# Kernel optimization log

Measured on AMD Instinct MI355X. Metric: run time of the kernel, lower is better.

## Reference

```python
"""Hybrid YOCO-style decoder trunk: retention layers (A) followed by dilated sliding-window attention layers (B) that share one K/V.

Inputs:  x   (BATCH, SEQ, D_MODEL) residual stream
         mem (BATCH, 256, D_MODEL) fixed memory tokens
Output:  (BATCH, SEQ, D_MODEL)
Layers 0..N_A-1: RMSNorm -> one combined in-projection -> [multi-scale retention (chunkwise recurrent) | memory cross-attention],
  each branch multiplied by its own SiLU gate path, concatenated, one out-projection, residual add.
After the last A layer: RMSNorm + one projection -> K/V for the three dilation groups, shared by every B layer.
Layers N_A..DEPTH-1: RMSNorm -> one combined in-projection -> [dilated attention, three (window, dilation) head groups merged
  by their softmax denominators | memory cross-attention], SiLU gates, concatenation, one out-projection, residual add.
Final RMSNorm.
"""
import math
import jax, jax.numpy as jnp
from jax import lax

D_MODEL = 2048
BATCH = 4
SEQ = 4096
DEPTH = 4

N_A = DEPTH // 2
N_B = DEPTH - N_A
MEM_LEN = 256
RET_HEADS = 8
RET_DK = D_MODEL // 16
RET_DV = 2 * RET_DK
RET_CHUNK = 128
RET_THETA_BASE = 10000.0
DIL_CONFIG = ((128, 1), (512, 4), (2048, 16))
DIL_HEADS = 16
DIL_DH = D_MODEL // 16
DIL_BLOCK = 128
MEM_HEADS = 4
MEM_DH = D_MODEL // 8
EPS = 1e-6

RET_QK_W = RET_HEADS * RET_DK
RET_V_W = RET_HEADS * RET_DV
DIL_W = DIL_HEADS * DIL_DH
MEM_W = MEM_HEADS * MEM_DH
MIX_W_A = RET_V_W + MEM_W
MIX_W_B = DIL_W + MEM_W
IN_W_A = 2 * RET_QK_W + 2 * RET_V_W + 2 * MEM_W
IN_W_B = len(DIL_CONFIG) * DIL_W + DIL_W + 2 * MEM_W
KV_W = 2 * len(DIL_CONFIG) * DIL_W


def split_cols(a, widths):
    idx, acc = [], 0
    for w in widths[:-1]:
        acc += w
        idx.append(acc)
    return jnp.split(a, idx, axis=-1)


def rmsnorm(x, g):
    xf = x.astype(jnp.float32)
    y = xf * lax.rsqrt(jnp.mean(xf * xf, axis=-1, keepdims=True) + EPS) * g.astype(jnp.float32)
    return y.astype(x.dtype)


def rotary(t):
    S, half = t.shape[1], t.shape[-1] // 2
    inv = 1.0 / (RET_THETA_BASE ** jnp.linspace(0.0, 1.0, half, dtype=jnp.float32))
    ang = jnp.arange(S, dtype=jnp.float32)[:, None] * inv[None, :]
    cos = jnp.cos(ang)[None, :, None, :]
    sin = jnp.sin(ang)[None, :, None, :]
    tf = t.astype(jnp.float32)
    t1, t2 = tf[..., :half], tf[..., half:]
    return jnp.concatenate([t1 * cos - t2 * sin, t1 * sin + t2 * cos], axis=-1)


def retention(q, k, v):
    B, S, H, Dk = q.shape
    Dv = v.shape[-1]
    C = math.gcd(S, RET_CHUNK)
    N = S // C
    log_g = jnp.log1p(-(2.0 ** (-5.0 - jnp.arange(H, dtype=jnp.float32))))
    qc = q.reshape(B, N, C, H, Dk)
    kc = k.reshape(B, N, C, H, Dk)
    vc = v.astype(jnp.float32).reshape(B, N, C, H, Dv)
    pos = jnp.arange(C, dtype=jnp.float32)
    rel = pos[:, None] - pos[None, :]
    decay_in = jnp.where(rel >= 0, jnp.exp(jnp.maximum(rel, 0.0)[None] * log_g[:, None, None]), 0.0)
    xi = jnp.exp((pos[None, :] + 1.0) * log_g[:, None])
    zeta = jnp.exp((C - 1.0 - pos[None, :]) * log_g[:, None])
    g_chunk = jnp.exp(C * log_g)
    s = jnp.einsum('bnqhd,bnkhd->bnhqk', qc, kc) * decay_in[None, None]
    o_in = jnp.einsum('bnhqk,bnkhe->bnqhe', s, vc)
    U = jnp.einsum('bnkhd,hk,bnkhe->bnhde', kc, zeta, vc)

    def step(R, U_n):
        return g_chunk[None, :, None, None] * R + U_n, R

    _, R_prev = lax.scan(step, jnp.zeros_like(U[:, 0]), jnp.moveaxis(U, 1, 0))
    cross = jnp.einsum('bnqhd,nbhde->bnqhe', qc, R_prev) * xi.T[None, None, :, :, None]
    return (o_in + cross).reshape(B, S, H, Dv)


def memory_branch(mq, gate, mem_n, w_mem_kv):
    B, S, _ = mq.shape
    M = mem_n.shape[1]
    mk, mv = split_cols(mem_n @ w_mem_kv, [MEM_W, MEM_W])
    q = mq.reshape(B, S, MEM_HEADS, MEM_DH)
    k = mk.reshape(B, M, MEM_HEADS, MEM_DH)
    v = mv.reshape(B, M, MEM_HEADS, MEM_DH)
    s = jnp.einsum('bshd,bmhd->bhsm', q, k).astype(jnp.float32) * (MEM_DH ** -0.5)
    p = jax.nn.softmax(s, axis=-1)
    o = jnp.einsum('bhsm,bmhd->bshd', p.astype(v.dtype), v).reshape(B, S, MEM_W)
    return o * jax.nn.silu(gate)


def dilated_group(q, k, v, dil, span):
    B, S, H, D = q.shape
    n = S // dil
    Qb = math.gcd(n, DIL_BLOCK)
    nb = n // Qb

    def to_res(t):
        return t.reshape(B, n, dil, H, D).transpose(0, 2, 1, 3, 4)

    qr = to_res(q).reshape(B, dil, nb, Qb, H, D)
    pad = ((0, 0), (0, 0), (span, 0), (0, 0), (0, 0))
    kr = jnp.pad(to_res(k), pad)
    vr = jnp.pad(to_res(v), pad)
    idx = jnp.arange(nb)[:, None] * Qb + jnp.arange(Qb + span)[None, :]
    kb = kr[:, :, idx]
    vb = vr[:, :, idx]
    dist = jnp.arange(Qb)[:, None] + span - jnp.arange(Qb + span)[None, :]
    band = (dist >= 0) & (dist <= span)
    mask = band[None] & ((idx - span)[:, None, :] >= 0)
    s = jnp.einsum('bgnqhd,bgnkhd->bgnhqk', qr, kb).astype(jnp.float32) * (D ** -0.5)
    s = jnp.where(mask[None, None, :, None], s, -1e30)
    m = jnp.max(s, axis=-1, keepdims=True)
    p = jnp.exp(s - m)
    l = jnp.sum(p, axis=-1)
    o = jnp.einsum('bgnhqk,bgnkhd->bgnqhd', p, vb.astype(jnp.float32))
    o = o / jnp.transpose(l, (0, 1, 2, 4, 3))[..., None]
    lse = jnp.transpose(m[..., 0] + jnp.log(l), (0, 1, 2, 4, 3))
    o = o.reshape(B, dil, n, H, D).transpose(0, 2, 1, 3, 4).reshape(B, S, H, D)
    lse = lse.reshape(B, dil, n, H).transpose(0, 2, 1, 3).reshape(B, S, H)
    return o, lse


def retention_layer(x, g, w_in, w_mem_kv, w_out, mem_n):
    B, S, _ = x.shape
    h = rmsnorm(x, g)
    q, k, v, gate_r, mq, gate_m = split_cols(h @ w_in, [RET_QK_W, RET_QK_W, RET_V_W, RET_V_W, MEM_W, MEM_W])
    q = rotary(q.reshape(B, S, RET_HEADS, RET_DK))
    k = rotary(k.reshape(B, S, RET_HEADS, RET_DK)) * (RET_DK ** -0.5)
    o = retention(q, k, v.reshape(B, S, RET_HEADS, RET_DV))
    o = o * lax.rsqrt(jnp.mean(o * o, axis=-1, keepdims=True) + EPS)
    o_ret = o.reshape(B, S, RET_V_W).astype(x.dtype) * jax.nn.silu(gate_r)
    o_mem = memory_branch(mq, gate_m, mem_n, w_mem_kv)
    return x + jnp.concatenate([o_ret, o_mem], axis=-1) @ w_out


def shared_kv(x, g, w_kv):
    B, S, _ = x.shape
    parts = split_cols(rmsnorm(x, g) @ w_kv, [DIL_W] * (2 * len(DIL_CONFIG)))
    return [t.reshape(B, S, DIL_HEADS, DIL_DH) for t in parts]


def dilated_layer(x, g, w_in, w_mem_kv, w_out, mem_n, kv):
    B, S, _ = x.shape
    h = rmsnorm(x, g)
    n_g = len(DIL_CONFIG)
    parts = split_cols(h @ w_in, [DIL_W] * n_g + [DIL_W, MEM_W, MEM_W])
    gate_d, mq, gate_m = parts[n_g], parts[n_g + 1], parts[n_g + 2]
    outs, lses = [], []
    for gi, (window, dil) in enumerate(DIL_CONFIG):
        q = parts[gi].reshape(B, S, DIL_HEADS, DIL_DH)
        o, lse = dilated_group(q, kv[2 * gi], kv[2 * gi + 1], dil, window // dil)
        outs.append(o)
        lses.append(lse)
    alpha = jax.nn.softmax(jnp.stack(lses, axis=0), axis=0)
    o = jnp.sum(alpha[..., None] * jnp.stack(outs, axis=0), axis=0)
    o_dil = o.reshape(B, S, DIL_W).astype(x.dtype) * jax.nn.silu(gate_d)
    o_mem = memory_branch(mq, gate_m, mem_n, w_mem_kv)
    return x + jnp.concatenate([o_dil, o_mem], axis=-1) @ w_out


def setup_inputs(seed: int = 0) -> dict:
    key = jax.random.key(seed)
    ks = jax.random.split(key, 14)
    f32 = jnp.float32

    def w(k, shape, fan_in):
        return jax.random.normal(k, shape, f32) * (fan_in ** -0.5)

    def gain(k, shape):
        return 1.0 + 0.02 * jax.random.normal(k, shape, f32)

    return {
        "x": jax.random.normal(ks[0], (BATCH, SEQ, D_MODEL), f32),
        "mem": jax.random.normal(ks[1], (BATCH, MEM_LEN, D_MODEL), f32),
        "norm_a": gain(ks[2], (N_A, D_MODEL)),
        "w_in_a": w(ks[3], (N_A, D_MODEL, IN_W_A), D_MODEL),
        "w_out_a": w(ks[4], (N_A, MIX_W_A, D_MODEL), MIX_W_A),
        "norm_b": gain(ks[5], (N_B, D_MODEL)),
        "w_in_b": w(ks[6], (N_B, D_MODEL, IN_W_B), D_MODEL),
        "w_out_b": w(ks[7], (N_B, MIX_W_B, D_MODEL), MIX_W_B),
        "w_mem_kv": w(ks[8], (DEPTH, D_MODEL, 2 * MEM_W), D_MODEL),
        "mem_norm_g": gain(ks[9], (D_MODEL,)),
        "kv_norm_g": gain(ks[10], (D_MODEL,)),
        "w_kv": w(ks[11], (D_MODEL, KV_W), D_MODEL),
        "final_norm_g": gain(ks[12], (D_MODEL,)),
    }


def reference(x, mem, norm_a, w_in_a, w_out_a, norm_b, w_in_b, w_out_b, w_mem_kv, mem_norm_g, kv_norm_g, w_kv, final_norm_g):
    mem_n = rmsnorm(mem, mem_norm_g)
    kv = None
    for layer in range(DEPTH):
        if layer < N_A:
            x = retention_layer(x, norm_a[layer], w_in_a[layer], w_mem_kv[layer], w_out_a[layer], mem_n)
            if layer == N_A - 1:
                kv = shared_kv(x, kv_norm_g, w_kv)
        else:
            j = layer - N_A
            x = dilated_layer(x, norm_b[j], w_in_b[j], w_mem_kv[layer], w_out_b[j], mem_n, kv)
    return rmsnorm(x, final_norm_g)
```

## Files before the change

### kernel.hip

```cpp
#include <hip/hip_runtime.h>
#include <hip/hip_cooperative_groups.h>
#include <cstdio>
#include <cstdint>
namespace cg = cooperative_groups;

#ifndef MK_SPLIT
#define MK_SPLIT 0
#endif

#ifndef PROBE_GEMM
#define PROBE_GEMM 0
#endif
#ifndef PROBE_RET
#define PROBE_RET 0
#endif
#ifndef PROBE_ATTN
#define PROBE_ATTN 0
#endif
#define LAS __attribute__((address_space(3)))
#define DI __device__ __forceinline__
typedef unsigned short bf16_t;
typedef short bf16x8 __attribute__((ext_vector_type(8)));
typedef short s16x4 __attribute__((ext_vector_type(4)));
typedef float f32x4 __attribute__((ext_vector_type(4)));
// ... 7 lines not shown
constexpr int LDS_BYTES = 144 * 1024;
constexpr float EPS = 1e-6f;
constexpr float LOG2E = 1.4426950408889634f, LN2 = 0.6931471805599453f;

constexpr size_t MiB = 1048576;
constexpr size_t WS_KV   = 0;
constexpr size_t WS_PROJA = 0;
constexpr size_t WS_MIXA = 256 * MiB;
constexpr size_t WS_WMEMT = 352 * MiB;
constexpr size_t WS_P    = 384 * MiB;
constexpr size_t WS_HA   = 384 * MiB;
constexpr size_t WS_RPREV = 448 * MiB;
constexpr size_t WS_WKVT = 448 * MiB;
constexpr size_t WS_MEMN = 512 * MiB;
constexpr size_t WS_HB   = 544 * MiB;
constexpr size_t WS_WIN  = 576 * MiB;
constexpr size_t WS_WOUT = 616 * MiB;
constexpr size_t WS_MEMKV = 628 * MiB;
constexpr size_t WS_COS  = 644 * MiB;
constexpr size_t WS_SIN  = 645 * MiB;
constexpr size_t WS_LSE  = 646 * MiB;
constexpr size_t WS_BAR  = 648 * MiB;
constexpr size_t WS_END  = 648 * MiB + 16384;

DI unsigned pk2(float a, float b) { nbf16x2 v; v[0] = (__bf16)a; v[1] = (__bf16)b; return __builtin_bit_cast(unsigned, v); }
DI float bflo(unsigned u) { return __uint_as_float(u << 16); }
DI float bfhi(unsigned u) { return __uint_as_float(u & 0xffff0000u); }
DI float silu_f(float x) { return x / (1.f + __expf(-x)); }
DI int crow(int i, int h) { return (i & 3) + 8 * (i >> 2) + 4 * h; }
DI float wave_sum(float v) {
#pragma unroll
    for (int o = 32; o >= 1; o >>= 1) v += __shfl_xor(v, o);
    return v;
}
#define MFMA32(a, b, c) __builtin_amdgcn_mfma_f32_32x32x16_bf16((a), (b), (c), 0, 0, 0)
template <int S> DI bf16x8 pack8(const f32x16& x) {
    u32x4 p; p[0] = pk2(x[8 * S], x[8 * S + 1]); p[1] = pk2(x[8 * S + 2], x[8 * S + 3]); p[2] = pk2(x[8 * S + 4], x[8 * S + 5]); p[3] = pk2(x[8 * S + 6], x[8 * S + 7]);
    return __builtin_bit_cast(bf16x8, p);
}
DI bf16x8 tr_pair(LAS unsigned char* lo_p, LAS unsigned char* hi_p) {
    s16x4 lo = __builtin_amdgcn_ds_read_tr16_b64_v4i16((LAS s16x4*)lo_p);
    s16x4 hi = __builtin_amdgcn_ds_read_tr16_b64_v4i16((LAS s16x4*)hi_p);
    return __builtin_shufflevector(lo, hi, 0, 1, 2, 3, 4, 5, 6, 7);
}
DI f32x16 zero16() { f32x16 z; for (int i = 0; i < 16; ++i) z[i] = 0.f; return z; }

namespace pg8 {
constexpr int BM = 256, BK = 64, HALF = 128, HTB = HALF * BK * 2, STAGE_BYTES = 8 * HTB, NXCD = 8, WGM = 8;
DI int lds_byte(int r, int c) { const int st = (r >> 4) * 2 + (c >> 5), rr = r & 15, cc = c & 31, ob = rr * 64 + cc * 2; return st * 1024 + (ob ^ (((ob >> 9) & 1) << 5)); }
DI void stage_rc(int b, int& R, int& C) { const int st = b / 1024, sb = b % 1024, swz = sb ^ (((sb >> 9) & 1) << 5); R = (st >> 1) * 16 + swz / 64; C = (st & 1) * 32 + (swz % 64) / 2; }
DI int perm32(int rho) { const int n = rho >> 4, i = rho & 15; return 8 * (i >> 2) + 4 * n + (i & 3); }
struct Unit { int pm, pn; };
struct Gemm { const bf16_t* A; const bf16_t* Bt; int M, N, K, lda, dil; };
struct StaticOrder {
    int nM, nN, nwg, G, c;
    DI void init(int M, int N, int G_, int c_) { nM = M / BM; nN = N / BM; nwg = nM * nN; G = G_; c = c_; }
    DI bool next(int i, Unit& u) const {
        const long L = (long)i * G + c; if (L >= nwg) return false;
        int wgid = (int)L; { const int q = nwg / NXCD, r = nwg % NXCD, xcd = wgid % NXCD, off = wgid / NXCD; wgid = (xcd < r ? xcd * (q + 1) : r * (q + 1) + (xcd - r) * q) + off; }
        const int nig = WGM * nN, gid = wgid / nig, fm = gid * WGM, gsz = (nM - fm) < WGM ? (nM - fm) : WGM;
        u.pm = fm + ((wgid % nig) % gsz); u.pn = (wgid % nig) / gsz; return true;
    }
};
DI size_t arow0(int pm, int dil) {
    const int m0 = pm * BM; if (dil == 1) return (size_t)m0;
    const int b = m0 >> 12, rem = m0 & 4095, n = 4096 / dil, r = rem / n, i0 = rem % n;
    return (size_t)(b * 4096 + i0 * dil + r);
}
struct EpiBf16 {
    static constexpr bool PERM = true;
    bf16_t* O; int ldc; int hm; const float* ss; int dil;
    DI void operator()(const f32x4 (&acc)[2][2][4][2], const Unit& u, int wr, int wc, int fr, int fq) const {
        const int row0 = u.pm * BM + wr * 64 + fr, col0 = u.pn * BM + wc * 32 + 8 * fq;
#pragma unroll
        for (int ai = 0; ai < 2; ++ai)
#pragma unroll
            for (int m = 0; m < 4; ++m) { const int row = row0 + ai * HALF + m * 16;
#pragma unroll
                for (int bj = 0; bj < 2; ++bj) { const f32x4 v0 = acc[ai][bj][m][0], v1 = acc[ai][bj][m][1];
                    u32x4 w; w.x = pk2(v0[0], v0[1]); w.y = pk2(v0[2], v0[3]); w.z = pk2(v1[0], v1[1]); w.w = pk2(v1[2], v1[3]);
                    const int col = col0 + bj * HALF;
                    bf16_t* dst = hm ? O + ((size_t)(col >> 7) * T_TOK + row) * 128 + (col & 127) : O + (size_t)row * ldc + col;
                    *(u32x4*)dst = w; } }
    }
};
struct EpiRes {
    static constexpr bool PERM = true;
    const float* xin; float* xout;
    DI void operator()(const f32x4 (&acc)[2][2][4][2], const Unit& u, int wr, int wc, int fr, int fq) const {
        const int row0 = u.pm * BM + wr * 64 + fr, col0 = u.pn * BM + wc * 32 + 8 * fq;
#pragma unroll
        for (int ai = 0; ai < 2; ++ai)
#pragma unroll
            for (int m = 0; m < 4; ++m) { const size_t off = (size_t)(row0 + ai * HALF + m * 16) * DM + col0;
                f32x4 b[2][2];
#pragma unroll
                for (int bj = 0; bj < 2; ++bj)
#pragma unroll
                    for (int n = 0; n < 2; ++n) b[bj][n] = *(const f32x4*)(xin + off + bj * HALF + n * 4);
#pragma unroll
                for (int bj = 0; bj < 2; ++bj)
#pragma unroll
                    for (int n = 0; n < 2; ++n) *(f32x4*)(xout + off + bj * HALF + n * 4) = b[bj][n] + acc[ai][bj][m][n]; }
    }
};

template <class Epi>
DI void gemm_phase(LAS unsigned char* lds, const Gemm g, const StaticOrder& S, const Epi& E) {
    int tid = threadIdx.x;
    asm volatile("" : "+v"(tid)); __builtin_assume(tid >= 0 && tid < NT);
    const int wid = __builtin_amdgcn_readfirstlane(tid >> 6), lane = tid & 63, wr = wid >> 2, wc = wid & 3, fr = lane & 15, fq = lane >> 4;
    const int K = g.K, nt = K / BK;
    unsigned voffA[2], voffB[2];
#pragma unroll
    for (int i = 0; i < 2; ++i) { int R, C; stage_rc(tid * 16 + i * 8192, R, C); const int Rb = Epi::PERM ? ((R & ~31) + perm32(R & 31)) : R;
        voffA[i] = (unsigned)(R * g.dil * g.lda + C) * 2u; voffB[i] = (unsigned)(Rb * K + C) * 2u; }
    const size_t kstep = (size_t)(BK * 2);
    const size_t hstepA = (size_t)HALF * g.dil * g.lda * 2, hstepB = (size_t)HALF * K * 2, tstepB = 2 * hstepB;
// ... 516 lines not shown
            asm volatile("s_waitcnt vmcnt(0)" ::: "memory");
        } else {
            XB_SPIN(xb_ld(&bar[XB_XGEN(b.x)]) == gen, bar);
            __builtin_amdgcn_fence(__ATOMIC_ACQUIRE, "agent");
            asm volatile("s_waitcnt vmcnt(0)" ::: "memory");
        }
    }
    __syncthreads();
}


struct Params {
    const float *x, *mem, *norm_a, *w_in_a, *w_out_a, *norm_b, *w_in_b, *w_out_b, *w_mem_kv, *mem_norm_g, *kv_norm_g, *w_kv, *final_norm_g;
    float* out; unsigned char* ws; int ph_lo, ph_hi;
};
enum { K_PRO = 0, K_A_GEMM, K_A_STATE, K_A_RETOUT, K_A_OUT, K_A_NORM, K_KV, K_B_NORM, K_B_GEMM, K_B_ATTN, K_B_MERGE, K_B_OUT, K_FINAL };

struct TrJob { const float* W; int K, N, nsrc0, ncols; bf16_t* WT; int drow0; };
DI bool tr_job(const Params& p, int kind, int la, int lb, int j, TrJob& t) {
    unsigned char* ws = p.ws;
    bf16_t* Win = (bf16_t*)(ws + WS_WIN); bf16_t* Wout = (bf16_t*)(ws + WS_WOUT);
    if (kind == K_PRO || (kind == K_A_NORM && la == 0)) {
        const int l = (kind == K_PRO) ? 0 : 1;
        if (j == 0) { t = TrJob{p.w_in_a + (size_t)l * 2048 * 8192, 2048, 8192, 0, 8192, Win, 0}; return true; }
        if (j == 1) { t = TrJob{p.w_out_a + (size_t)l * 3072 * 2048, 3072, 2048, 0, 2048, Wout, 0}; return true; }
        if (kind == K_PRO && j < 6) { t = TrJob{p.w_mem_kv + (size_t)(j - 2) * 2048 * 2048, 2048, 2048, 0, 2048, (bf16_t*)(ws + WS_WMEMT), (j - 2) * 2048}; return true; }
        return false;
    }
    if (kind == K_A_NORM) { if (j == 0) { t = TrJob{p.w_kv, 2048, 12288, 0, 12288, (bf16_t*)(ws + WS_WKVT), 0}; return true; } return false; }
    if (kind == K_B_NORM) {
        const float* wi = p.w_in_b + (size_t)lb * 2048 * 10240;
        switch (j) {
            case 0: t = TrJob{wi, 2048, 10240, 0, 2048, Win, 0}; return true;
            case 1: t = TrJob{wi, 2048, 10240, 8192, 1024, Win, 2048}; return true;
            case 2: t = TrJob{wi, 2048, 10240, 9216, 1024, Win, 3072}; return true;
            case 3: t = TrJob{wi, 2048, 10240, 6144, 2048, Win, 4096}; return true;
            case 4: t = TrJob{wi, 2048, 10240, 2048, 2048, Win, 6144}; return true;
            case 5: t = TrJob{wi, 2048, 10240, 4096, 2048, Win, 8192}; return true;
            case 6: t = TrJob{p.w_out_b + (size_t)lb * 3072 * 2048, 3072, 2048, 0, 2048, Wout, 0}; return true;
            default: return false;
        }
    }
    return false;
}
DI bool gemm_job(const Params& p, int kind, int la, int j, int G, int bid, pg8::Gemm& g, pg8::EpiBf16& E, int& c) {
    unsigned char* ws = p.ws; c = bid;
    bf16_t* Win = (bf16_t*)(ws + WS_WIN);
    if (kind == K_A_GEMM) {
        if (j == 0) { g = pg8::Gemm{(bf16_t*)(ws + WS_HA), Win, T_TOK, 8192, 2048, 2048, 1}; E = pg8::EpiBf16{(bf16_t*)(ws + WS_PROJA), 8192, 0, nullptr, 1}; return true; }
        if (j == 1 && la == 0) { g = pg8::Gemm{(bf16_t*)(ws + WS_MEMN), (bf16_t*)(ws + WS_WMEMT), 1024, 8192, 2048, 2048, 1}; E = pg8::EpiBf16{(bf16_t*)(ws + WS_MEMKV), 8192, 0, nullptr, 1}; c = (bid + G / 2) % G; return true; }
        return false;
    }
    if (kind == K_KV) {
        if (j >= 3) return false;
        const int dil = (j == 0) ? 1 : (j == 1 ? 4 : 16);
        g = pg8::Gemm{(bf16_t*)(ws + WS_HA), (bf16_t*)(ws + WS_WKVT) + (size_t)j * 4096 * 2048, T_TOK, 4096, 2048, 2048, dil};
        E = pg8::EpiBf16{(bf16_t*)(ws + WS_KV) + (size_t)j * T_TOK * 4096, 4096, 1, nullptr, dil}; return true;
    }
    if (kind == K_B_GEMM) {
        bf16_t* hB = (bf16_t*)(ws + WS_HB); bf16_t* projB = (bf16_t*)(ws + WS_P);
        if (j == 0) { g = pg8::Gemm{hB, Win, 8192, 6144, 2048, 2048, 1}; E = pg8::EpiBf16{projB, 10240, 0, nullptr, 1}; return true; }
        if (j == 1) { g = pg8::Gemm{hB, Win + (size_t)6144 * 2048, 8192, 2048, 2048, 2048, 4}; E = pg8::EpiBf16{projB + 6144, 10240, 0, nullptr, 4}; return true; }
        if (j == 2) { g = pg8::Gemm{hB, Win + (size_t)8192 * 2048, 8192, 2048, 2048, 2048, 16}; E = pg8::EpiBf16{projB + 8192, 10240, 0, nullptr, 16}; return true; }
        return false;
    }
    return false;
}

__global__ void __launch_bounds__(NT, 2) yoco_fwd(Params p) {
    extern __shared__ __attribute__((aligned(16))) unsigned char lds_raw[];
    LAS unsigned char* lds = (LAS unsigned char*)lds_raw;
    const int G = gridDim.x, bid = blockIdx.x;
    volatile LAS unsigned* bst = (volatile LAS unsigned*)(lds + LDS_BYTES - 16);
    if (threadIdx.x < 2) bst[threadIdx.x] = 0u;
    __syncthreads();
    XcdBarrier xbar = xcd_barrier_post((unsigned*)(p.ws + WS_BAR), bst);
#pragma unroll 1
    for (int ph = p.ph_lo; ph < p.ph_hi; ++ph) {
        int tid = threadIdx.x;
        asm volatile("" : "+v"(tid)); __builtin_assume(tid >= 0 && tid < NT);
        const int lane = tid & 63, wave = __builtin_amdgcn_readfirstlane(tid >> 6);
        const int gw = bid * 8 + wave, ngw = G * 8;
        unsigned char* ws = p.ws;
        int kind, la = 0, lb = 0, hb = 0;
        if (ph == 0) kind = K_PRO;
        else if (ph <= 10) { la = (ph - 1) / 5; kind = K_A_GEMM + (ph - 1) % 5; }
        else if (ph == 11) kind = K_KV;
        else if (ph <= 31) { const int idx = ph - 12; lb = idx / 10; hb = (idx / 5) % 2; kind = K_B_NORM + idx % 5; }
        else kind = K_FINAL;

        if (kind == K_PRO || kind == K_A_NORM || (kind == K_B_NORM && hb == 0)) {
            LAS float* scr = (LAS float*)(lds + wave * 16640);
            TrJob t;
#pragma unroll 1
            for (int j = 0; tr_job(p, kind, la, lb, j, t); ++j) transpose_seg(t.W, t.K, t.N, t.nsrc0, t.ncols, t.WT, t.drow0, scr, gw, ngw, lane);
        }
        if (kind == K_PRO || kind == K_A_NORM || kind == K_B_NORM) {
            if (kind == K_PRO) {
                norm_rows(p.mem, p.mem_norm_g, (bf16_t*)(ws + WS_MEMN), 1024, gw, ngw, lane);
                float* cosT = (float*)(ws + WS_COS); float* sinT = (float*)(ws + WS_SIN);
                for (int i = bid * NT + tid; i < 4096 * 64; i += G * NT) { const int pos = i >> 6, j = i & 63;
                    const float inv = 1.0f / powf(10000.0f, (float)j * (1.0f / 63.0f)); const float ang = (float)pos * inv;
                    cosT[i] = cosf(ang); sinT[i] = sinf(ang); }
            }
            const float* xin; const float* gg; bf16_t* ho; int nrows;
            if (kind == K_PRO) { xin = p.x; gg = p.norm_a; ho = (bf16_t*)(ws + WS_HA); nrows = T_TOK; }
            else if (kind == K_A_NORM) { xin = p.out; gg = (la == 0) ? p.norm_a + 2048 : p.kv_norm_g; ho = (bf16_t*)(ws + WS_HA); nrows = T_TOK; }
            else { xin = p.out + (size_t)hb * 8192 * DM; gg = p.norm_b + lb * 2048; ho = (bf16_t*)(ws + WS_HB); nrows = 8192; }
            norm_rows(xin, gg, ho, nrows, gw, ngw, lane);
        }
        if (kind == K_A_GEMM || kind == K_KV || kind == K_B_GEMM) {
            pg8::Gemm g; pg8::EpiBf16 E; int c;
#pragma unroll 1
            for (int rep = 0; rep < 1 + PROBE_GEMM; ++rep)
#pragma unroll 1
            for (int j = 0; gemm_job(p, kind, la, j, G, bid, g, E, c); ++j) { pg8::StaticOrder S; S.init(g.M, g.N, G, c); pg8::gemm_phase(lds, g, S, E); }
        }
        if (kind == K_A_OUT || kind == K_B_OUT) {
            pg8::Gemm g; pg8::EpiRes E;
            if (kind == K_A_OUT) { g = pg8::Gemm{(bf16_t*)(ws + WS_MIXA), (bf16_t*)(ws + WS_WOUT), T_TOK, 2048, 3072, 3072, 1}; E = pg8::EpiRes{la == 0 ? p.x : p.out, p.out}; }
            else { float* xh = p.out + (size_t)hb * 8192 * DM; g = pg8::Gemm{(bf16_t*)(ws + WS_P), (bf16_t*)(ws + WS_WOUT), 8192, 2048, 3072, 10240, 1}; E = pg8::EpiRes{xh, xh}; }
            pg8::StaticOrder S; S.init(g.M, g.N, G, bid); pg8::gemm_phase(lds, g, S, E);
        }
        if (kind == K_A_STATE) {
#pragma unroll 1
            for (int rep = 0; rep < 1 + PROBE_RET; ++rep)
#pragma unroll 1
            for (int it = bid; it < 128; it += G) { __syncthreads(); ret_state_item(lds, (bf16_t*)(ws + WS_PROJA), (bf16_t*)(ws + WS_RPREV), (float*)(ws + WS_COS), (float*)(ws + WS_SIN), it, tid); }
        }
        if (kind == K_B_ATTN) {
            bf16_t* projB = (bf16_t*)(ws + WS_P); float* lse = (float*)(ws + WS_LSE);
#pragma unroll 1
            for (int rep = 0; rep < 1 + PROBE_ATTN; ++rep)
#pragma unroll 1
            for (int it = bid; it < 1536; it += G) {
                const bool dry = PROBE_ATTN && (rep + p.ph_lo == 0);
                const int head = it & 15, blkr = (it >> 4) & 31, gi = it >> 9;
                const int n = (gi == 0) ? 4096 : (gi == 1 ? 1024 : 256);
                const int colq = (gi == 0) ? 0 : (gi == 1 ? 6144 : 8192);
                const int ml0 = blkr * 256, i0 = (ml0 & 4095) % n; const size_t mg0 = (size_t)hb * 8192 + ml0;
                const bf16_t* kvg = (bf16_t*)(ws + WS_KV) + (size_t)gi * T_TOK * 4096;
                dil_attn_item(lds, projB + (size_t)ml0 * 10240 + colq + head * 128, 10240, kvg + ((size_t)head * T_TOK + mg0) * 128, kvg + ((size_t)(16 + head) * T_TOK + mg0) * 128,
                              lse + ((size_t)gi * 8192 + ml0) * 16 + head, i0, tid, dry);
            }
        }
        if (kind == K_A_STATE || kind == K_B_ATTN) {
            const bool isA = (kind == K_A_STATE);
            const int nit = isA ? 256 : 128;
            const int first = (isA && G >= 256) ? 128 : 0;
            const bf16_t* memKV = (bf16_t*)(ws + WS_MEMKV);
            if (bid >= first) {
#pragma unroll 1
                for (int rep = 0; rep < 1 + (PROBE_ATTN | PROBE_RET); ++rep)
#pragma unroll 1
                for (int it = bid - first; it < nit; it += G - first) {
                    const bool dry = (PROBE_ATTN | PROBE_RET) && (rep + p.ph_lo == 0);
                    const int mh = it & 3, blkr = it >> 2; const size_t row0 = (size_t)blkr * 256;
                    const int b = isA ? (blkr >> 4) : (hb * 2 + (blkr >> 4)); const int layer = isA ? la : 2 + lb;
                    const bf16_t* km = memKV + (size_t)b * 256 * 8192 + layer * 2048 + mh * 256;
                    const bf16_t* qp; const bf16_t* gp; bf16_t* op; size_t ldq, ldo;
                    if (isA) { const bf16_t* pa = (bf16_t*)(ws + WS_PROJA) + row0 * 8192; qp = pa + 6144 + mh * 256; gp = pa + 7168 + mh * 256; ldq = 8192; op = (bf16_t*)(ws + WS_MIXA) + row0 * 3072 + 2048 + mh * 256; ldo = 3072; }
                    else { bf16_t* pb = (bf16_t*)(ws + WS_P) + row0 * 10240; qp = pb + 2048 + mh * 256; gp = pb + 3072 + mh * 256; ldq = 10240; op = pb + 2048 + mh * 256; ldo = 10240; }
                    mem_attn_item(lds, qp, ldq, gp, ldq, op, ldo, km, km + 1024, tid, dry);
                }
            }
        }
        if (kind == K_A_RETOUT) {
#pragma unroll 1
            for (int rep = 0; rep < 1 + PROBE_RET; ++rep)
#pragma unroll 1
            for (int it = bid; it < 1024; it += G) ret_out_item(lds, (bf16_t*)(ws + WS_PROJA), (bf16_t*)(ws + WS_RPREV), (bf16_t*)(ws + WS_MIXA), (float*)(ws + WS_COS), (float*)(ws + WS_SIN), it, tid);
        }
        if (kind == K_B_MERGE) {
            bf16_t* projB = (bf16_t*)(ws + WS_P); const float* lse = (const float*)(ws + WS_LSE);
#pragma unroll 1
            for (int rep = 0; rep < 1 + PROBE_ATTN; ++rep)
#pragma unroll 1
            for (int tl = gw; tl < 8192; tl += ngw) {
                const bool dry = PROBE_ATTN && (rep + p.ph_lo == 0);
                const int b = tl >> 12, ti = tl & 4095;
                const int m1 = b * 4096 + (ti & 3) * 1024 + (ti >> 2), m2 = b * 4096 + (ti & 15) * 256 + (ti >> 4);
                bf16_t* r0 = projB + (size_t)tl * 10240; const bf16_t* r1 = projB + (size_t)m1 * 10240 + 6144; const bf16_t* r2 = projB + (size_t)m2 * 10240 + 8192;
#pragma unroll
                for (int j = 0; j < 4; ++j) {
                    const int col = j * 512 + lane * 8, head = col >> 7;
                    const float l0 = lse[(size_t)tl * 16 + head], l1 = lse[((size_t)8192 + m1) * 16 + head], l2 = lse[((size_t)16384 + m2) * 16 + head];
                    const float mx = fmaxf(l0, fmaxf(l1, l2));
                    float a0 = __expf(l0 - mx), a1 = __expf(l1 - mx), a2 = __expf(l2 - mx); const float rs = 1.f / (a0 + a1 + a2); a0 *= rs; a1 *= rs; a2 *= rs;
                    const u32x4 v0 = *(const u32x4*)(r0 + col), v1 = *(const u32x4*)(r1 + col), v2 = *(const u32x4*)(r2 + col), gv = *(const u32x4*)(r0 + 4096 + col);
                    u32x4 ov;
#pragma unroll
                    for (int k = 0; k < 4; ++k) {
                        const float ea = a0 * bflo(v0[k]) + a1 * bflo(v1[k]) + a2 * bflo(v2[k]), eb = a0 * bfhi(v0[k]) + a1 * bfhi(v1[k]) + a2 * bfhi(v2[k]);
                        ov[k] = pk2(ea * silu_f(bflo(gv[k])), eb * silu_f(bfhi(gv[k])));
                    }
                    if (!dry) *(u32x4*)(r0 + col) = ov;
                }
            }
        }
        if (kind == K_FINAL) {
#pragma unroll 1
            for (int m = gw; m < T_TOK; m += ngw) {
                float* xr = p.out + (size_t)m * DM;
                f32x4 v[8]; float s = 0.f;
#pragma unroll
                for (int j = 0; j < 8; ++j) { v[j] = ((const f32x4*)xr)[lane + 64 * j]; s += (v[j].x * v[j].x + v[j].y * v[j].y) + (v[j].z * v[j].z + v[j].w * v[j].w); }
                const float rstd = rsqrtf(wave_sum(s) * (1.f / DM) + EPS);
#pragma unroll
                for (int j = 0; j < 8; ++j) { const f32x4 gg = ((const f32x4*)p.final_norm_g)[lane + 64 * j]; ((f32x4*)xr)[lane + 64 * j] = v[j] * rstd * gg; }
            }
        }
        if (ph + 1 < p.ph_hi) { if (ph == p.ph_lo) cg::this_grid().sync(); else xcd_barrier(xbar); }
    }
}

constexpr int N_PHASES = 1 + 2 * 5 + 1 + 4 * 5 + 1;

extern "C" void kernel_launch(void* const* d_in, const int* in_sizes, int n_in, void* d_out, int out_size, void* d_ws, size_t ws_size, hipStream_t stream) {
    static int grid = 0;
    if (grid == 0) {
        if (ws_size < WS_END) { fprintf(stderr, "kernel_launch: workspace too small: %zu < %zu\n", ws_size, (size_t)WS_END); grid = -1; return; }
        int dev = 0, cus = 0, per_cu = 0;
        hipGetDevice(&dev);
        hipDeviceGetAttribute(&cus, hipDeviceAttributeMultiprocessorCount, dev);
        if (hipFuncSetAttribute((const void*)yoco_fwd, hipFuncAttributeMaxDynamicSharedMemorySize, LDS_BYTES) != hipSuccess) { fprintf(stderr, "kernel_launch: hipFuncSetAttribute failed\n"); grid = -1; return; }
        if (hipOccupancyMaxActiveBlocksPerMultiprocessor(&per_cu, (const void*)yoco_fwd, NT, LDS_BYTES) != hipSuccess || per_cu < 1) { fprintf(stderr, "kernel_launch: occupancy query gave %d\n", per_cu); per_cu = 1; }
        (void)hipGetLastError();
        grid = cus;
        fprintf(stderr, "kernel_launch: grid %d (cus %d, per_cu %d), ws %zu\n", grid, cus, per_cu, ws_size);
    }
    if (grid < 0) return;
// ... 19 lines not shown
```

Measured before the change: 5.432 ms.

## Fuse RMSNorm into residual epilogues and hide weight transposes in later phases

The standalone RMSNorm phases are removed. The residual-add epilogue of the out-projection now writes the gain-scaled bf16 activations and atomically accumulates per-row sums of squares. The following GEMM epilogues apply the rsqrt row scale, which is valid because the normalization scale factors out of the matmul. Weight transposes for later layers are moved into phases that leave compute idle, such as the retention state, attention and KV phases, where a subset of blocks runs them. This cuts the phase count and its grid barriers, and removes one read and one write pass over the residual stream per layer. The cost is float atomics on row sums and a change in bf16 rounding order, since the activation is rounded before normalization rather than after.

After: 5.365 ms. No clear change (-1.2%).

```diff
diff --git a/kernel.hip b/kernel.hip
--- a/kernel.hip
+++ b/kernel.hip
@@ -45,14 +45,15 @@
 constexpr size_t WS_WKVT = 448 * MiB;
 constexpr size_t WS_MEMN = 512 * MiB;
 constexpr size_t WS_HB   = 544 * MiB;
-constexpr size_t WS_WIN  = 576 * MiB;
-constexpr size_t WS_WOUT = 616 * MiB;
-constexpr size_t WS_MEMKV = 628 * MiB;
-constexpr size_t WS_COS  = 644 * MiB;
-constexpr size_t WS_SIN  = 645 * MiB;
-constexpr size_t WS_LSE  = 646 * MiB;
-constexpr size_t WS_BAR  = 648 * MiB;
-constexpr size_t WS_END  = 648 * MiB + 16384;
+constexpr size_t WS_WIN  = 608 * MiB;
+constexpr size_t WS_WOUT = 648 * MiB;
+constexpr size_t WS_MEMKV = 660 * MiB;
+constexpr size_t WS_COS  = 676 * MiB;
+constexpr size_t WS_SIN  = 677 * MiB;
+constexpr size_t WS_LSE  = 678 * MiB;
+constexpr size_t WS_BAR  = 679 * MiB + 512 * 1024;
+constexpr size_t WS_SS   = 679 * MiB + 512 * 1024 + 65536;
+constexpr size_t WS_END  = 680 * MiB;
 
 DI unsigned pk2(float a, float b) { nbf16x2 v; v[0] = (__bf16)a; v[1] = (__bf16)b; return __builtin_bit_cast(unsigned, v); }
 DI float bflo(unsigned u) { return __uint_as_float(u << 16); }
@@ -83,6 +84,11 @@
 DI int perm32(int rho) { const int n = rho >> 4, i = rho & 15; return 8 * (i >> 2) + 4 * n + (i & 3); }
 struct Unit { int pm, pn; };
 struct Gemm { const bf16_t* A; const bf16_t* Bt; int M, N, K, lda, dil; };
+DI size_t arow0(int pm, int dil) {
+    const int m0 = pm * BM; if (dil == 1) return (size_t)m0;
+    const int b = m0 >> 12, rem = m0 & 4095, n = 4096 / dil, r = rem / n, i0 = rem % n;
+    return (size_t)(b * 4096 + i0 * dil + r);
+}
 struct StaticOrder {
     int nM, nN, nwg, G, c;
     DI void init(int M, int N, int G_, int c_) { nM = M / BM; nN = N / BM; nwg = nM * nN; G = G_; c = c_; }
@@ -93,22 +99,20 @@
         u.pm = fm + ((wgid % nig) % gsz); u.pn = (wgid % nig) / gsz; return true;
     }
 };
-DI size_t arow0(int pm, int dil) {
-    const int m0 = pm * BM; if (dil == 1) return (size_t)m0;
-    const int b = m0 >> 12, rem = m0 & 4095, n = 4096 / dil, r = rem / n, i0 = rem % n;
-    return (size_t)(b * 4096 + i0 * dil + r);
-}
 struct EpiBf16 {
     static constexpr bool PERM = true;
     bf16_t* O; int ldc; int hm; const float* ss; int dil;
     DI void operator()(const f32x4 (&acc)[2][2][4][2], const Unit& u, int wr, int wc, int fr, int fq) const {
         const int row0 = u.pm * BM + wr * 64 + fr, col0 = u.pn * BM + wc * 32 + 8 * fq;
+        const size_t tok0 = arow0(u.pm, dil);
 #pragma unroll
         for (int ai = 0; ai < 2; ++ai)
 #pragma unroll
             for (int m = 0; m < 4; ++m) { const int row = row0 + ai * HALF + m * 16;
-#pragma unroll
-                for (int bj = 0; bj < 2; ++bj) { const f32x4 v0 = acc[ai][bj][m][0], v1 = acc[ai][bj][m][1];
+                float rs = 1.f;
+                if (ss) rs = rsqrtf(ss[tok0 + (size_t)(wr * 64 + fr + ai * HALF + m * 16) * dil] * (1.f / DM) + EPS);
+#pragma unroll
+                for (int bj = 0; bj < 2; ++bj) { const f32x4 v0 = acc[ai][bj][m][0] * rs, v1 = acc[ai][bj][m][1] * rs;
                     u32x4 w; w.x = pk2(v0[0], v0[1]); w.y = pk2(v0[2], v0[3]); w.z = pk2(v1[0], v1[1]); w.w = pk2(v1[2], v1[3]);
                     const int col = col0 + bj * HALF;
                     bf16_t* dst = hm ? O + ((size_t)(col >> 7) * T_TOK + row) * 128 + (col & 127) : O + (size_t)row * ldc + col;
@@ -117,22 +121,36 @@
 };
 struct EpiRes {
     static constexpr bool PERM = true;
-    const float* xin; float* xout;
+    const float* xin; float* xout; const float* g1; bf16_t* h1; const float* g2; bf16_t* h2; float* ss;
     DI void operator()(const f32x4 (&acc)[2][2][4][2], const Unit& u, int wr, int wc, int fr, int fq) const {
         const int row0 = u.pm * BM + wr * 64 + fr, col0 = u.pn * BM + wc * 32 + 8 * fq;
+        f32x4 ga[2][2], gb[2][2];
+#pragma unroll
+        for (int bj = 0; bj < 2; ++bj)
+#pragma unroll
+            for (int n = 0; n < 2; ++n) { ga[bj][n] = h1 ? *(const f32x4*)(g1 + col0 + bj * HALF + n * 4) : (f32x4){0.f, 0.f, 0.f, 0.f}; gb[bj][n] = h2 ? *(const f32x4*)(g2 + col0 + bj * HALF + n * 4) : (f32x4){0.f, 0.f, 0.f, 0.f}; }
 #pragma unroll
         for (int ai = 0; ai < 2; ++ai)
 #pragma unroll
-            for (int m = 0; m < 4; ++m) { const size_t off = (size_t)(row0 + ai * HALF + m * 16) * DM + col0;
+            for (int m = 0; m < 4; ++m) { const int row = row0 + ai * HALF + m * 16; const size_t off = (size_t)row * DM + col0;
                 f32x4 b[2][2];
 #pragma unroll
                 for (int bj = 0; bj < 2; ++bj)
 #pragma unroll
                     for (int n = 0; n < 2; ++n) b[bj][n] = *(const f32x4*)(xin + off + bj * HALF + n * 4);
-#pragma unroll
-                for (int bj = 0; bj < 2; ++bj)
-#pragma unroll
-                    for (int n = 0; n < 2; ++n) *(f32x4*)(xout + off + bj * HALF + n * 4) = b[bj][n] + acc[ai][bj][m][n]; }
+                float sq = 0.f;
+#pragma unroll
+                for (int bj = 0; bj < 2; ++bj) {
+#pragma unroll
+                    for (int n = 0; n < 2; ++n) { b[bj][n] = b[bj][n] + acc[ai][bj][m][n]; *(f32x4*)(xout + off + bj * HALF + n * 4) = b[bj][n];
+                        sq += (b[bj][n].x * b[bj][n].x + b[bj][n].y * b[bj][n].y) + (b[bj][n].z * b[bj][n].z + b[bj][n].w * b[bj][n].w); }
+                    if (h1) { const f32x4 p0 = b[bj][0] * ga[bj][0], p1 = b[bj][1] * ga[bj][1];
+                        u32x4 w; w.x = pk2(p0.x, p0.y); w.y = pk2(p0.z, p0.w); w.z = pk2(p1.x, p1.y); w.w = pk2(p1.z, p1.w); *(u32x4*)(h1 + off + bj * HALF) = w; }
+                    if (h2) { const f32x4 p0 = b[bj][0] * gb[bj][0], p1 = b[bj][1] * gb[bj][1];
+                        u32x4 w; w.x = pk2(p0.x, p0.y); w.y = pk2(p0.z, p0.w); w.z = pk2(p1.x, p1.y); w.w = pk2(p1.z, p1.w); *(u32x4*)(h2 + off + bj * HALF) = w; }
+                }
+                if (ss) { sq += __shfl_xor(sq, 16); sq += __shfl_xor(sq, 32); if (fq == 0) atomicAdd(ss + row, sq); }
+            }
     }
 };
 
@@ -679,22 +697,24 @@
     const float *x, *mem, *norm_a, *w_in_a, *w_out_a, *norm_b, *w_in_b, *w_out_b, *w_mem_kv, *mem_norm_g, *kv_norm_g, *w_kv, *final_norm_g;
     float* out; unsigned char* ws; int ph_lo, ph_hi;
 };
-enum { K_PRO = 0, K_A_GEMM, K_A_STATE, K_A_RETOUT, K_A_OUT, K_A_NORM, K_KV, K_B_NORM, K_B_GEMM, K_B_ATTN, K_B_MERGE, K_B_OUT, K_FINAL };
+enum { K_PRO = 0, K_A_GEMM, K_A_STATE, K_A_RETOUT, K_A_OUT, K_KV, K_B_GEMM, K_B_ATTN, K_B_MERGE, K_B_OUT, K_FINAL };
+enum { T_NONE = 0, T_PRO, T_A0_STATE, T_A1_STATE, T_A1_OUT, T_KV, T_B0H1_ATTN, T_B1H0_GEMM };
 
 struct TrJob { const float* W; int K, N, nsrc0, ncols; bf16_t* WT; int drow0; };
-DI bool tr_job(const Params& p, int kind, int la, int lb, int j, TrJob& t) {
-    unsigned char* ws = p.ws;
+DI bool tr_job(const Params& p, unsigned char* ws, int tag, int j, TrJob& t) {
     bf16_t* Win = (bf16_t*)(ws + WS_WIN); bf16_t* Wout = (bf16_t*)(ws + WS_WOUT);
-    if (kind == K_PRO || (kind == K_A_NORM && la == 0)) {
-        const int l = (kind == K_PRO) ? 0 : 1;
-        if (j == 0) { t = TrJob{p.w_in_a + (size_t)l * 2048 * 8192, 2048, 8192, 0, 8192, Win, 0}; return true; }
-        if (j == 1) { t = TrJob{p.w_out_a + (size_t)l * 3072 * 2048, 3072, 2048, 0, 2048, Wout, 0}; return true; }
-        if (kind == K_PRO && j < 6) { t = TrJob{p.w_mem_kv + (size_t)(j - 2) * 2048 * 2048, 2048, 2048, 0, 2048, (bf16_t*)(ws + WS_WMEMT), (j - 2) * 2048}; return true; }
+    if (tag == T_PRO) {
+        if (j == 0) { t = TrJob{p.w_in_a, 2048, 8192, 0, 8192, Win, 0}; return true; }
+        if (j == 1) { t = TrJob{p.w_out_a, 3072, 2048, 0, 2048, Wout, 0}; return true; }
+        if (j < 6) { t = TrJob{p.w_mem_kv + (size_t)(j - 2) * 2048 * 2048, 2048, 2048, 0, 2048, (bf16_t*)(ws + WS_WMEMT), (j - 2) * 2048}; return true; }
         return false;
     }
-    if (kind == K_A_NORM) { if (j == 0) { t = TrJob{p.w_kv, 2048, 12288, 0, 12288, (bf16_t*)(ws + WS_WKVT), 0}; return true; } return false; }
-    if (kind == K_B_NORM) {
-        const float* wi = p.w_in_b + (size_t)lb * 2048 * 10240;
+    if (tag == T_A0_STATE) { if (j == 0) { t = TrJob{p.w_in_a + (size_t)2048 * 8192, 2048, 8192, 0, 8192, Win, 0}; return true; } return false; }
+    if (tag == T_A1_OUT) { if (j == 0) { t = TrJob{p.w_kv, 2048, 12288, 0, 12288, (bf16_t*)(ws + WS_WKVT), 0}; return true; } return false; }
+    if (tag == T_KV) { if (j == 0) { t = TrJob{p.w_out_b, 3072, 2048, 0, 2048, Wout, 0}; return true; } return false; }
+    if (tag == T_B1H0_GEMM) { if (j == 0) { t = TrJob{p.w_out_b + (size_t)3072 * 2048, 3072, 2048, 0, 2048, Wout, 0}; return true; } return false; }
+    if (tag == T_A1_STATE || tag == T_B0H1_ATTN) {
+        const float* wi = p.w_in_b + (tag == T_A1_STATE ? 0 : (size_t)2048 * 10240);
         switch (j) {
             case 0: t = TrJob{wi, 2048, 10240, 0, 2048, Win, 0}; return true;
             case 1: t = TrJob{wi, 2048, 10240, 8192, 1024, Win, 2048}; return true;
@@ -702,17 +722,17 @@
             case 3: t = TrJob{wi, 2048, 10240, 6144, 2048, Win, 4096}; return true;
             case 4: t = TrJob{wi, 2048, 10240, 2048, 2048, Win, 6144}; return true;
             case 5: t = TrJob{wi, 2048, 10240, 4096, 2048, Win, 8192}; return true;
-            case 6: t = TrJob{p.w_out_b + (size_t)lb * 3072 * 2048, 3072, 2048, 0, 2048, Wout, 0}; return true;
+            case 6: if (tag == T_A1_STATE) { t = TrJob{p.w_out_a + (size_t)3072 * 2048, 3072, 2048, 0, 2048, Wout, 0}; return true; } return false;
             default: return false;
         }
     }
     return false;
 }
-DI bool gemm_job(const Params& p, int kind, int la, int j, int G, int bid, pg8::Gemm& g, pg8::EpiBf16& E, int& c) {
-    unsigned char* ws = p.ws; c = bid;
-    bf16_t* Win = (bf16_t*)(ws + WS_WIN);
+DI bool gemm_job(const Params& p, unsigned char* ws, int kind, int la, int lb, int hb, int j, int G, int bid, pg8::Gemm& g, pg8::EpiBf16& E, int& c) {
+    c = bid;
+    bf16_t* Win = (bf16_t*)(ws + WS_WIN); const float* SS = (const float*)(ws + WS_SS);
     if (kind == K_A_GEMM) {
-        if (j == 0) { g = pg8::Gemm{(bf16_t*)(ws + WS_HA), Win, T_TOK, 8192, 2048, 2048, 1}; E = pg8::EpiBf16{(bf16_t*)(ws + WS_PROJA), 8192, 0, nullptr, 1}; return true; }
+        if (j == 0) { g = pg8::Gemm{(bf16_t*)(ws + WS_HA), Win, T_TOK, 8192, 2048, 2048, 1}; E = pg8::EpiBf16{(bf16_t*)(ws + WS_PROJA), 8192, 0, la == 0 ? nullptr : SS, 1}; return true; }
         if (j == 1 && la == 0) { g = pg8::Gemm{(bf16_t*)(ws + WS_MEMN), (bf16_t*)(ws + WS_WMEMT), 1024, 8192, 2048, 2048, 1}; E = pg8::EpiBf16{(bf16_t*)(ws + WS_MEMKV), 8192, 0, nullptr, 1}; c = (bid + G / 2) % G; return true; }
         return false;
     }
@@ -720,13 +740,14 @@
         if (j >= 3) return false;
         const int dil = (j == 0) ? 1 : (j == 1 ? 4 : 16);
         g = pg8::Gemm{(bf16_t*)(ws + WS_HA), (bf16_t*)(ws + WS_WKVT) + (size_t)j * 4096 * 2048, T_TOK, 4096, 2048, 2048, dil};
-        E = pg8::EpiBf16{(bf16_t*)(ws + WS_KV) + (size_t)j * T_TOK * 4096, 4096, 1, nullptr, dil}; return true;
+        E = pg8::EpiBf16{(bf16_t*)(ws + WS_KV) + (size_t)j * T_TOK * 4096, 4096, 1, SS + T_TOK, dil}; return true;
     }
     if (kind == K_B_GEMM) {
-        bf16_t* hB = (bf16_t*)(ws + WS_HB); bf16_t* projB = (bf16_t*)(ws + WS_P);
-        if (j == 0) { g = pg8::Gemm{hB, Win, 8192, 6144, 2048, 2048, 1}; E = pg8::EpiBf16{projB, 10240, 0, nullptr, 1}; return true; }
-        if (j == 1) { g = pg8::Gemm{hB, Win + (size_t)6144 * 2048, 8192, 2048, 2048, 2048, 4}; E = pg8::EpiBf16{projB + 6144, 10240, 0, nullptr, 4}; return true; }
-        if (j == 2) { g = pg8::Gemm{hB, Win + (size_t)8192 * 2048, 8192, 2048, 2048, 2048, 16}; E = pg8::EpiBf16{projB + 8192, 10240, 0, nullptr, 16}; return true; }
+        bf16_t* hB = (bf16_t*)(ws + WS_HB) + (size_t)hb * 8192 * DM; bf16_t* projB = (bf16_t*)(ws + WS_P);
+        const float* ssb = SS + (size_t)(1 + lb) * T_TOK + (size_t)hb * 8192;
+        if (j == 0) { g = pg8::Gemm{hB, Win, 8192, 6144, 2048, 2048, 1}; E = pg8::EpiBf16{projB, 10240, 0, ssb, 1}; return true; }
+        if (j == 1) { g = pg8::Gemm{hB, Win + (size_t)6144 * 2048, 8192, 2048, 2048, 2048, 4}; E = pg8::EpiBf16{projB + 6144, 10240, 0, ssb, 4}; return true; }
+        if (j == 2) { g = pg8::Gemm{hB, Win + (size_t)8192 * 2048, 8192, 2048, 2048, 2048, 16}; E = pg8::EpiBf16{projB + 8192, 10240, 0, ssb, 16}; return true; }
         return false;
     }
     return false;
@@ -735,78 +756,76 @@
 __global__ void __launch_bounds__(NT, 2) yoco_fwd(Params p) {
     extern __shared__ __attribute__((aligned(16))) unsigned char lds_raw[];
     LAS unsigned char* lds = (LAS unsigned char*)lds_raw;
-    const int G = gridDim.x, bid = blockIdx.x;
+    const int bid = blockIdx.x;
     volatile LAS unsigned* bst = (volatile LAS unsigned*)(lds + LDS_BYTES - 16);
     if (threadIdx.x < 2) bst[threadIdx.x] = 0u;
     __syncthreads();
-    XcdBarrier xbar = xcd_barrier_post((unsigned*)(p.ws + WS_BAR), bst);
+    (void)xcd_barrier_post((unsigned*)(p.ws + WS_BAR), bst);
 #pragma unroll 1
     for (int ph = p.ph_lo; ph < p.ph_hi; ++ph) {
         int tid = threadIdx.x;
         asm volatile("" : "+v"(tid)); __builtin_assume(tid >= 0 && tid < NT);
         const int lane = tid & 63, wave = __builtin_amdgcn_readfirstlane(tid >> 6);
+        int G = gridDim.x; asm volatile("" : "+s"(G));
         const int gw = bid * 8 + wave, ngw = G * 8;
-        unsigned char* ws = p.ws;
+        unsigned char* ws = p.ws; asm volatile("" : "+s"(ws));
         int kind, la = 0, lb = 0, hb = 0;
         if (ph == 0) kind = K_PRO;
-        else if (ph <= 10) { la = (ph - 1) / 5; kind = K_A_GEMM + (ph - 1) % 5; }
-        else if (ph == 11) kind = K_KV;
-        else if (ph <= 31) { const int idx = ph - 12; lb = idx / 10; hb = (idx / 5) % 2; kind = K_B_NORM + idx % 5; }
+        else if (ph <= 8) { la = (ph - 1) / 4; kind = K_A_GEMM + (ph - 1) % 4; }
+        else if (ph == 9) kind = K_KV;
+        else if (ph <= 25) { const int idx = ph - 10; lb = idx / 8; hb = (idx / 4) % 2; kind = K_B_GEMM + idx % 4; }
         else kind = K_FINAL;
-
-        if (kind == K_PRO || kind == K_A_NORM || (kind == K_B_NORM && hb == 0)) {
-            LAS float* scr = (LAS float*)(lds + wave * 16640);
-            TrJob t;
-#pragma unroll 1
-            for (int j = 0; tr_job(p, kind, la, lb, j, t); ++j) transpose_seg(t.W, t.K, t.N, t.nsrc0, t.ncols, t.WT, t.drow0, scr, gw, ngw, lane);
-        }
-        if (kind == K_PRO || kind == K_A_NORM || kind == K_B_NORM) {
-            if (kind == K_PRO) {
-                norm_rows(p.mem, p.mem_norm_g, (bf16_t*)(ws + WS_MEMN), 1024, gw, ngw, lane);
-                float* cosT = (float*)(ws + WS_COS); float* sinT = (float*)(ws + WS_SIN);
-                for (int i = bid * NT + tid; i < 4096 * 64; i += G * NT) { const int pos = i >> 6, j = i & 63;
-                    const float inv = 1.0f / powf(10000.0f, (float)j * (1.0f / 63.0f)); const float ang = (float)pos * inv;
-                    cosT[i] = cosf(ang); sinT[i] = sinf(ang); }
-            }
-            const float* xin; const float* gg; bf16_t* ho; int nrows;
-            if (kind == K_PRO) { xin = p.x; gg = p.norm_a; ho = (bf16_t*)(ws + WS_HA); nrows = T_TOK; }
-            else if (kind == K_A_NORM) { xin = p.out; gg = (la == 0) ? p.norm_a + 2048 : p.kv_norm_g; ho = (bf16_t*)(ws + WS_HA); nrows = T_TOK; }
-            else { xin = p.out + (size_t)hb * 8192 * DM; gg = p.norm_b + lb * 2048; ho = (bf16_t*)(ws + WS_HB); nrows = 8192; }
-            norm_rows(xin, gg, ho, nrows, gw, ngw, lane);
+        int ttag = T_NONE, tgw = gw, tngw = ngw; bool t_first = false;
+        if (kind == K_PRO) { ttag = T_PRO; t_first = true; }
+        else if (kind == K_A_STATE) { ttag = (la == 0) ? T_A0_STATE : T_A1_STATE; if (G >= 256) { tgw = (bid - 128) * 8 + wave; tngw = (G - 128) * 8; if (bid < 128) ttag = T_NONE; } }
+        else if (kind == K_A_OUT && la == 1) ttag = T_A1_OUT;
+        else if (kind == K_KV) ttag = T_KV;
+        else if (kind == K_B_ATTN && lb == 0 && hb == 1) ttag = T_B0H1_ATTN;
+        else if (kind == K_B_GEMM && lb == 1 && hb == 0) ttag = T_B1H0_GEMM;
+
+        if (kind == K_PRO) {
+            norm_rows(p.mem, p.mem_norm_g, (bf16_t*)(ws + WS_MEMN), 1024, gw, ngw, lane);
+            float* cosT = (float*)(ws + WS_COS); float* sinT = (float*)(ws + WS_SIN); float* SSw = (float*)(ws + WS_SS);
+            for (int i = bid * NT + tid; i < 4096 * 64; i += G * NT) { const int pos = i >> 6, j = i & 63;
+                const float inv = 1.0f / powf(10000.0f, (float)j * (1.0f / 63.0f)); const float ang = (float)pos * inv;
+                cosT[i] = cosf(ang); sinT[i] = sinf(ang); }
+            for (int i = bid * NT + tid; i < 3 * T_TOK; i += G * NT) SSw[i] = 0.f;
+            norm_rows(p.x, p.norm_a, (bf16_t*)(ws + WS_HA), T_TOK, gw, ngw, lane);
         }
         if (kind == K_A_GEMM || kind == K_KV || kind == K_B_GEMM) {
             pg8::Gemm g; pg8::EpiBf16 E; int c;
 #pragma unroll 1
-            for (int rep = 0; rep < 1 + PROBE_GEMM; ++rep)
-#pragma unroll 1
-            for (int j = 0; gemm_job(p, kind, la, j, G, bid, g, E, c); ++j) { pg8::StaticOrder S; S.init(g.M, g.N, G, c); pg8::gemm_phase(lds, g, S, E); }
+            for (int j = 0; gemm_job(p, ws, kind, la, lb, hb, j, G, bid, g, E, c); ++j) { pg8::StaticOrder S; S.init(g.M, g.N, G, c); pg8::gemm_phase(lds, g, S, E); }
         }
         if (kind == K_A_OUT || kind == K_B_OUT) {
-            pg8::Gemm g; pg8::EpiRes E;
-            if (kind == K_A_OUT) { g = pg8::Gemm{(bf16_t*)(ws + WS_MIXA), (bf16_t*)(ws + WS_WOUT), T_TOK, 2048, 3072, 3072, 1}; E = pg8::EpiRes{la == 0 ? p.x : p.out, p.out}; }
-            else { float* xh = p.out + (size_t)hb * 8192 * DM; g = pg8::Gemm{(bf16_t*)(ws + WS_P), (bf16_t*)(ws + WS_WOUT), 8192, 2048, 3072, 10240, 1}; E = pg8::EpiRes{xh, xh}; }
+            pg8::Gemm g; pg8::EpiRes E; float* SSw = (float*)(ws + WS_SS);
+            if (kind == K_A_OUT) {
+                g = pg8::Gemm{(bf16_t*)(ws + WS_MIXA), (bf16_t*)(ws + WS_WOUT), T_TOK, 2048, 3072, 3072, 1};
+                if (la == 0) E = pg8::EpiRes{p.x, p.out, p.norm_a + 2048, (bf16_t*)(ws + WS_HA), nullptr, nullptr, SSw};
+                else E = pg8::EpiRes{p.out, p.out, p.kv_norm_g, (bf16_t*)(ws + WS_HA), p.norm_b, (bf16_t*)(ws + WS_HB), SSw + T_TOK};
+            } else {
+                float* xh = p.out + (size_t)hb * 8192 * DM;
+                g = pg8::Gemm{(bf16_t*)(ws + WS_P), (bf16_t*)(ws + WS_WOUT), 8192, 2048, 3072, 10240, 1};
+                if (lb == 0) E = pg8::EpiRes{xh, xh, p.norm_b + 2048, (bf16_t*)(ws + WS_HB) + (size_t)hb * 8192 * DM, nullptr, nullptr, SSw + 2 * T_TOK + (size_t)hb * 8192};
+                else E = pg8::EpiRes{xh, xh, nullptr, nullptr, nullptr, nullptr, nullptr};
+            }
             pg8::StaticOrder S; S.init(g.M, g.N, G, bid); pg8::gemm_phase(lds, g, S, E);
         }
         if (kind == K_A_STATE) {
-#pragma unroll 1
-            for (int rep = 0; rep < 1 + PROBE_RET; ++rep)
 #pragma unroll 1
             for (int it = bid; it < 128; it += G) { __syncthreads(); ret_state_item(lds, (bf16_t*)(ws + WS_PROJA), (bf16_t*)(ws + WS_RPREV), (float*)(ws + WS_COS), (float*)(ws + WS_SIN), it, tid); }
         }
         if (kind == K_B_ATTN) {
             bf16_t* projB = (bf16_t*)(ws + WS_P); float* lse = (float*)(ws + WS_LSE);
 #pragma unroll 1
-            for (int rep = 0; rep < 1 + PROBE_ATTN; ++rep)
-#pragma unroll 1
             for (int it = bid; it < 1536; it += G) {
-                const bool dry = PROBE_ATTN && (rep + p.ph_lo == 0);
                 const int head = it & 15, blkr = (it >> 4) & 31, gi = it >> 9;
                 const int n = (gi == 0) ? 4096 : (gi == 1 ? 1024 : 256);
                 const int colq = (gi == 0) ? 0 : (gi == 1 ? 6144 : 8192);
                 const int ml0 = blkr * 256, i0 = (ml0 & 4095) % n; const size_t mg0 = (size_t)hb * 8192 + ml0;
                 const bf16_t* kvg = (bf16_t*)(ws + WS_KV) + (size_t)gi * T_TOK * 4096;
                 dil_attn_item(lds, projB + (size_t)ml0 * 10240 + colq + head * 128, 10240, kvg + ((size_t)head * T_TOK + mg0) * 128, kvg + ((size_t)(16 + head) * T_TOK + mg0) * 128,
-                              lse + ((size_t)gi * 8192 + ml0) * 16 + head, i0, tid, dry);
+                              lse + ((size_t)gi * 8192 + ml0) * 16 + head, i0, tid);
             }
         }
         if (kind == K_A_STATE || kind == K_B_ATTN) {
@@ -816,33 +835,25 @@
             const bf16_t* memKV = (bf16_t*)(ws + WS_MEMKV);
             if (bid >= first) {
 #pragma unroll 1
-                for (int rep = 0; rep < 1 + (PROBE_ATTN | PROBE_RET); ++rep)
-#pragma unroll 1
                 for (int it = bid - first; it < nit; it += G - first) {
-                    const bool dry = (PROBE_ATTN | PROBE_RET) && (rep + p.ph_lo == 0);
                     const int mh = it & 3, blkr = it >> 2; const size_t row0 = (size_t)blkr * 256;
                     const int b = isA ? (blkr >> 4) : (hb * 2 + (blkr >> 4)); const int layer = isA ? la : 2 + lb;
                     const bf16_t* km = memKV + (size_t)b * 256 * 8192 + layer * 2048 + mh * 256;
                     const bf16_t* qp; const bf16_t* gp; bf16_t* op; size_t ldq, ldo;
                     if (isA) { const bf16_t* pa = (bf16_t*)(ws + WS_PROJA) + row0 * 8192; qp = pa + 6144 + mh * 256; gp = pa + 7168 + mh * 256; ldq = 8192; op = (bf16_t*)(ws + WS_MIXA) + row0 * 3072 + 2048 + mh * 256; ldo = 3072; }
                     else { bf16_t* pb = (bf16_t*)(ws + WS_P) + row0 * 10240; qp = pb + 2048 + mh * 256; gp = pb + 3072 + mh * 256; ldq = 10240; op = pb + 2048 + mh * 256; ldo = 10240; }
-                    mem_attn_item(lds, qp, ldq, gp, ldq, op, ldo, km, km + 1024, tid, dry);
+                    mem_attn_item(lds, qp, ldq, gp, ldq, op, ldo, km, km + 1024, tid);
                 }
             }
         }
         if (kind == K_A_RETOUT) {
-#pragma unroll 1
-            for (int rep = 0; rep < 1 + PROBE_RET; ++rep)
 #pragma unroll 1
             for (int it = bid; it < 1024; it += G) ret_out_item(lds, (bf16_t*)(ws + WS_PROJA), (bf16_t*)(ws + WS_RPREV), (bf16_t*)(ws + WS_MIXA), (float*)(ws + WS_COS), (float*)(ws + WS_SIN), it, tid);
         }
         if (kind == K_B_MERGE) {
             bf16_t* projB = (bf16_t*)(ws + WS_P); const float* lse = (const float*)(ws + WS_LSE);
 #pragma unroll 1
-            for (int rep = 0; rep < 1 + PROBE_ATTN; ++rep)
-#pragma unroll 1
             for (int tl = gw; tl < 8192; tl += ngw) {
-                const bool dry = PROBE_ATTN && (rep + p.ph_lo == 0);
                 const int b = tl >> 12, ti = tl & 4095;
                 const int m1 = b * 4096 + (ti & 3) * 1024 + (ti >> 2), m2 = b * 4096 + (ti & 15) * 256 + (ti >> 4);
                 bf16_t* r0 = projB + (size_t)tl * 10240; const bf16_t* r1 = projB + (size_t)m1 * 10240 + 6144; const bf16_t* r2 = projB + (size_t)m2 * 10240 + 8192;
@@ -859,7 +870,7 @@
                         const float ea = a0 * bflo(v0[k]) + a1 * bflo(v1[k]) + a2 * bflo(v2[k]), eb = a0 * bfhi(v0[k]) + a1 * bfhi(v1[k]) + a2 * bfhi(v2[k]);
                         ov[k] = pk2(ea * silu_f(bflo(gv[k])), eb * silu_f(bfhi(gv[k])));
                     }
-                    if (!dry) *(u32x4*)(r0 + col) = ov;
+                    *(u32x4*)(r0 + col) = ov;
                 }
             }
         }
@@ -875,11 +886,21 @@
                 for (int j = 0; j < 8; ++j) { const f32x4 gg = ((const f32x4*)p.final_norm_g)[lane + 64 * j]; ((f32x4*)xr)[lane + 64 * j] = v[j] * rstd * gg; }
             }
         }
-        if (ph + 1 < p.ph_hi) { if (ph == p.ph_lo) cg::this_grid().sync(); else xcd_barrier(xbar); }
-    }
-}
-
-constexpr int N_PHASES = 1 + 2 * 5 + 1 + 4 * 5 + 1;
+        if (ttag != T_NONE) {
+            __syncthreads();
+            LAS float* scr = (LAS float*)(lds + wave * 16640);
+            TrJob t;
+#pragma unroll 1
+            for (int j = 0; tr_job(p, ws, ttag, j, t); ++j) transpose_seg(t.W, t.K, t.N, t.nsrc0, t.ncols, t.WT, t.drow0, scr, tgw, tngw, lane);
+        }
+        if (ph + 1 < p.ph_hi) {
+            if (ph == p.ph_lo) cg::this_grid().sync();
+            else { XcdBarrier xb; xb.bar = (unsigned*)(ws + WS_BAR); xb.x = xb_xcc_id(); xb.st = (volatile LAS unsigned*)(lds + LDS_BYTES - 16); xcd_barrier(xb); }
+        }
+    }
+}
+
+constexpr int N_PHASES = 1 + 2 * 4 + 1 + 4 * 4 + 1;
 
 extern "C" void kernel_launch(void* const* d_in, const int* in_sizes, int n_in, void* d_out, int out_size, void* d_ws, size_t ws_size, hipStream_t stream) {
     static int grid = 0;
```
